# Optimization experiments

Measured on AMD Instinct MI355X. Metric: run time of the kernel, lower is better.

Reference implementation:

```python
"""One hybrid decoder layer with parallel head groups (Hymba-style integration).

The normalised residual stream feeds ONE combined input projection whose columns are
partitioned between two head groups:
  * group A (8 heads x 64): native sparse attention (compressed-block, gathered top-k
    selected-block and sliding-window branches, own K/V per branch, sigmoid gates),
  * group B (512 channels = 8 channel groups x 64): short gated convolution
    y = B * conv_w3(C * h),
and each group has its own SiLU gate path (Mamba-style widening). The gated group
outputs are concatenated and mapped back by ONE output projection, then added to x.

Inputs : x (BATCH, SEQ, D_MODEL) float32; every weight carries a leading DEPTH axis.
Output : (BATCH, SEQ, D_MODEL).
"""
import jax, jax.numpy as jnp
from jax import lax
import numpy as np

D_MODEL = 1024
BATCH = 8
SEQ = 4096
DEPTH = 1

D_MIX = D_MODEL
HEAD_DIM = 64
NSA_HEADS = 8
NSA_KV_HEADS = 2
NSA_GROUP = NSA_HEADS // NSA_KV_HEADS
D_NSA = NSA_HEADS * HEAD_DIM
D_KV = NSA_KV_HEADS * HEAD_DIM
D_CONV = D_MIX - D_NSA
CONV_WIDTH = 3
N_BRANCH = 3
ROPE_THETA = 500000.0
ROT_DIM = HEAD_DIM // 4
CMP_LEN = 32
CMP_STRIDE = 16
CMP_HIDDEN = 2 * HEAD_DIM
SEL_BLOCK = 64
SEL_TOPK = 16
WINDOW = 512
Q_BLOCK = 64
EPS = 1e-6
NEG_INF = -1e30
FORCE_SCORE = 1e9
SPLIT_SIZES = (D_NSA, 6 * D_KV, N_BRANCH * NSA_HEADS, D_NSA, D_CONV, D_CONV, D_CONV, D_CONV)
D_IN = sum(SPLIT_SIZES)
SPLIT_POINTS = tuple(int(v) for v in np.cumsum(SPLIT_SIZES)[:-1])


def rms_norm(x, w):
    xf = x.astype(jnp.float32)
    xf = xf * lax.rsqrt(jnp.mean(xf * xf, axis=-1, keepdims=True) + EPS)
    return (xf * w.astype(jnp.float32)).astype(x.dtype)


def apply_rope(x, pos):
    inv_freq = ROPE_THETA ** (-jnp.arange(0, ROT_DIM, 2, dtype=jnp.float32) / ROT_DIM)
    ang = pos.astype(jnp.float32)[:, None] * inv_freq[None, :]
    cos = jnp.cos(ang)[:, None, :]
    sin = jnp.sin(ang)[:, None, :]
    xr = x[..., :ROT_DIM].astype(jnp.float32)
    x1, x2 = xr[..., :ROT_DIM // 2], xr[..., ROT_DIM // 2:]
    rot = jnp.concatenate([x1 * cos - x2 * sin, x2 * cos + x1 * sin], axis=-1)
    return jnp.concatenate([rot.astype(x.dtype), x[..., ROT_DIM:]], axis=-1)


def masked_softmax(s, mask):
    p = jax.nn.softmax(jnp.where(mask, s, NEG_INF), axis=-1)
    return jnp.where(mask, p, 0.0)


def compress_blocks(kv, pos_emb, w1, b1, w2):
    B_, S_, G_, dh = kv.shape
    halves = kv.reshape(B_, S_ // CMP_STRIDE, CMP_STRIDE, G_, dh)
    blocks = jnp.concatenate([halves[:, :-1], halves[:, 1:]], axis=2)
    blocks = blocks + pos_emb[None, None, :, None, :]
    nc = blocks.shape[1]
    flat = jnp.moveaxis(blocks, 3, 2).reshape(B_, nc, G_, CMP_LEN * dh)
    hid = jax.nn.silu(jnp.einsum('bcgf,fh->bcgh', flat, w1) + b1)
    return jnp.einsum('bcgh,hd->bcgd', hid, w2)


def cmp_sel_overlap(nc, ns):
    cs = jnp.arange(nc) * CMP_STRIDE
    ce = cs + CMP_LEN
    ss = jnp.arange(ns) * SEL_BLOCK
    se = ss + SEL_BLOCK
    ov = jnp.clip(jnp.minimum(ce[:, None], se[None, :]) - jnp.maximum(cs[:, None], ss[None, :]), 0)
    return ov.astype(jnp.float32) / CMP_LEN


def hybrid_layer(x, norm_w, w_in, q_norm_w, k_norm_w, cmp_k_pos, cmp_k_w1, cmp_k_b1, cmp_k_w2,
                 cmp_v_pos, cmp_v_w1, cmp_v_b1, cmp_v_w2, conv_w, conv_b, w_out):
    B_, S_, _ = x.shape
    G, R, dh = NSA_KV_HEADS, NSA_GROUP, HEAD_DIM
    nc = S_ // CMP_STRIDE - 1
    ns = S_ // SEL_BLOCK
    n_sel = min(SEL_TOPK, ns)
    nqb = S_ // Q_BLOCK

    h = rms_norm(x, norm_w)
    proj = jnp.einsum('bsd,de->bse', h, w_in)
    q, kv_all, gate_logits, nsa_z, cv_h, cv_b, cv_c, cv_z = jnp.split(proj, SPLIT_POINTS, axis=-1)

    pos = jnp.arange(S_)
    q = apply_rope(rms_norm(q.reshape(B_, S_, NSA_HEADS, dh), q_norm_w), pos)
    k_c, v_c, k_s, v_s, k_w, v_w = [t.reshape(B_, S_, G, dh) for t in jnp.split(kv_all, 6, axis=-1)]
    cmp_end = jnp.arange(nc) * CMP_STRIDE + (CMP_LEN - 1)
    k_c = apply_rope(rms_norm(compress_blocks(k_c, cmp_k_pos, cmp_k_w1, cmp_k_b1, cmp_k_w2),
                              k_norm_w[0]), cmp_end)
    v_c = compress_blocks(v_c, cmp_v_pos, cmp_v_w1, cmp_v_b1, cmp_v_w2)
    k_s = apply_rope(rms_norm(k_s, k_norm_w[1]), pos)
    k_w = apply_rope(rms_norm(k_w, k_norm_w[2]), pos)
    k_sel_blk = k_s.reshape(B_, ns, SEL_BLOCK, G, dh).transpose(0, 3, 1, 2, 4)
    v_sel_blk = v_s.reshape(B_, ns, SEL_BLOCK, G, dh).transpose(0, 3, 1, 2, 4)
    pad = ((0, 0), (WINDOW, 0), (0, 0), (0, 0))
    k_w_pad = jnp.pad(k_w, pad)
    v_w_pad = jnp.pad(v_w, pad)
    overlap = cmp_sel_overlap(nc, ns)
    scale = HEAD_DIM ** -0.5
    b_ix = jnp.arange(B_)[:, None, None, None]
    g_ix = jnp.arange(G)[None, :, None, None]
    blk = jnp.arange(ns)
    tok_in_blk = jnp.arange(SEL_BLOCK)
    win_off = jnp.arange(Q_BLOCK + WINDOW)

    def query_block(args):
        qb, i = args
        t = i * Q_BLOCK + jnp.arange(Q_BLOCK)
        s_c = jnp.einsum('bgqrd,bcgd->bgqrc', qb, k_c).astype(jnp.float32) * scale
        p_c = masked_softmax(s_c, (cmp_end[None, :] <= t[:, None])[None, None, :, None, :])
        o_cmp = jnp.einsum('bgqrc,bcgd->bgqrd', p_c.astype(v_c.dtype), v_c)
        imp = jnp.einsum('bgqrc,cn->bgqn', p_c, overlap)
        cur = t[:, None] // SEL_BLOCK
        forced = (blk[None, :] == 0) | (blk[None, :] == cur) | (blk[None, :] == cur - 1)
        visible = blk[None, :] * SEL_BLOCK <= t[:, None]
        imp = jnp.where(forced, FORCE_SCORE, jnp.where(visible, imp, -1.0))
        _, idx = lax.top_k(imp, n_sel)
        k_g = k_sel_blk[b_ix, g_ix, idx]
        v_g = v_sel_blk[b_ix, g_ix, idx]
        s_s = jnp.einsum('bgqrd,bgqnld->bgqrnl', qb, k_g).astype(jnp.float32) * scale
        tok = idx[..., None] * SEL_BLOCK + tok_in_blk
        mask_s = tok <= t[None, None, :, None, None]
        n_tok = n_sel * SEL_BLOCK
        p_s = masked_softmax(s_s.reshape(B_, G, Q_BLOCK, R, n_tok),
                             mask_s.reshape(B_, G, Q_BLOCK, 1, n_tok))
        o_slc = jnp.einsum('bgqrm,bgqmd->bgqrd', p_s.astype(v_g.dtype),
                           v_g.reshape(B_, G, Q_BLOCK, n_tok, dh))
        start = i * Q_BLOCK
        k_wb = lax.dynamic_slice_in_dim(k_w_pad, start, Q_BLOCK + WINDOW, axis=1)
        v_wb = lax.dynamic_slice_in_dim(v_w_pad, start, Q_BLOCK + WINDOW, axis=1)
        key_pos = start - WINDOW + win_off
        mask_w = ((key_pos[None, :] <= t[:, None]) & (key_pos[None, :] > t[:, None] - WINDOW)
                  & (key_pos[None, :] >= 0))
        s_w = jnp.einsum('bgqrd,bkgd->bgqrk', qb, k_wb).astype(jnp.float32) * scale
        p_w = masked_softmax(s_w, mask_w[None, None, :, None, :])
        o_win = jnp.einsum('bgqrk,bkgd->bgqrd', p_w.astype(v_wb.dtype), v_wb)
        return o_cmp, o_slc, o_win

    q_blocks = q.reshape(B_, nqb, Q_BLOCK, G, R, dh).transpose(1, 0, 3, 2, 4, 5)
    o_cmp, o_slc, o_win = lax.map(query_block, (q_blocks, jnp.arange(nqb)))

    def unblock(o):
        return o.transpose(1, 0, 3, 2, 4, 5).reshape(B_, S_, NSA_HEADS, dh)

    gates = jax.nn.sigmoid(gate_logits.astype(jnp.float32)).astype(x.dtype)
    gates = gates.reshape(B_, S_, NSA_HEADS, N_BRANCH)
    o_nsa = (gates[..., 0:1] * unblock(o_cmp) + gates[..., 1:2] * unblock(o_slc)
             + gates[..., 2:3] * unblock(o_win))
    o_nsa = o_nsa.reshape(B_, S_, D_NSA) * jax.nn.silu(nsa_z)

    u = cv_c * cv_h
    conv = lax.conv_general_dilated(u, conv_w[:, None, :], window_strides=(1,),
                                    padding=[(CONV_WIDTH - 1, 0)],
                                    dimension_numbers=('NWC', 'WIO', 'NWC'),
                                    feature_group_count=D_CONV) + conv_b
    o_conv = cv_b * conv * jax.nn.silu(cv_z)

    mix = jnp.concatenate([o_nsa, o_conv], axis=-1)
    return x + jnp.einsum('bse,ed->bsd', mix, w_out)


def setup_inputs(seed: int = 0) -> dict:
    key = jax.random.key(seed)
    ks = jax.random.split(key, 17)
    L = DEPTH

    def nrm(k, shape, scale):
        return jax.random.normal(k, shape, jnp.float32) * scale

    f_in = CMP_LEN * HEAD_DIM
    return {
        "x": nrm(ks[0], (BATCH, SEQ, D_MODEL), 1.0),
        "norm_w": 1.0 + nrm(ks[1], (L, D_MODEL), 0.01),
        "w_in": nrm(ks[2], (L, D_MODEL, D_IN), D_MODEL ** -0.5),
        "q_norm_w": 1.0 + nrm(ks[3], (L, HEAD_DIM), 0.01),
        "k_norm_w": 1.0 + nrm(ks[4], (L, N_BRANCH, HEAD_DIM), 0.01),
        "cmp_k_pos": nrm(ks[5], (L, CMP_LEN, HEAD_DIM), 0.02),
        "cmp_k_w1": nrm(ks[6], (L, f_in, CMP_HIDDEN), f_in ** -0.5),
        "cmp_k_b1": nrm(ks[7], (L, CMP_HIDDEN), 0.01),
        "cmp_k_w2": nrm(ks[8], (L, CMP_HIDDEN, HEAD_DIM), CMP_HIDDEN ** -0.5),
        "cmp_v_pos": nrm(ks[9], (L, CMP_LEN, HEAD_DIM), 0.02),
        "cmp_v_w1": nrm(ks[10], (L, f_in, CMP_HIDDEN), f_in ** -0.5),
        "cmp_v_b1": nrm(ks[11], (L, CMP_HIDDEN), 0.01),
        "cmp_v_w2": nrm(ks[12], (L, CMP_HIDDEN, HEAD_DIM), CMP_HIDDEN ** -0.5),
        "conv_w": nrm(ks[13], (L, CONV_WIDTH, D_CONV), CONV_WIDTH ** -0.5),
        "conv_b": nrm(ks[14], (L, D_CONV), 0.01),
        "w_out": nrm(ks[15], (L, D_MIX, D_MODEL), D_MIX ** -0.5),
    }


def reference(x, norm_w, w_in, q_norm_w, k_norm_w, cmp_k_pos, cmp_k_w1, cmp_k_b1, cmp_k_w2,
              cmp_v_pos, cmp_v_w1, cmp_v_b1, cmp_v_w2, conv_w, conv_b, w_out):
    for l in range(DEPTH):
        x = hybrid_layer(x, norm_w[l], w_in[l], q_norm_w[l], k_norm_w[l], cmp_k_pos[l],
                         cmp_k_w1[l], cmp_k_b1[l], cmp_k_w2[l], cmp_v_pos[l], cmp_v_w1[l],
                         cmp_v_b1[l], cmp_v_w2[l], conv_w[l], conv_b[l], w_out[l])
    return x
```

## Files before the change

kernel.hip:

```cpp
#include <hip/hip_runtime.h>
#include <hip/hip_cooperative_groups.h>
#include <cstdio>
#include <cstdint>
namespace cg = cooperative_groups;

#ifndef FUSED
#define FUSED 1
#endif
#define REP0 1
#define REP1 1
#define REP2 1
#define REP3 1
#define REP4 1

#define DI __device__ __forceinline__
typedef unsigned short u16;
using bf16x8 = __attribute__((ext_vector_type(8))) short;
using s16x4 = __attribute__((ext_vector_type(4))) short;
using f32x4 = __attribute__((ext_vector_type(4))) float;
using f32x16 = __attribute__((ext_vector_type(16))) float;
using u32x4 = __attribute__((ext_vector_type(4))) unsigned;
using u32x2 = __attribute__((ext_vector_type(2))) unsigned;
typedef __bf16 bf2_t __attribute__((ext_vector_type(2)));
typedef float fl2_t __attribute__((ext_vector_type(2)));
// ... 284 lines not shown
          for (int n = 0; n < 4; ++n) {
            float4 o; o.x = xv[mm][n].x + acc[m][n][0]; o.y = xv[mm][n].y + acc[m][n][1]; o.z = xv[mm][n].z + acc[m][n][2]; o.w = xv[mm][n].w + acc[m][n][3];
            *(float4*)(p.out + ro + n * 16) = o;
          }
        }
        __builtin_amdgcn_sched_barrier(0);
      }
    } else {
      const int b = m0 >> 12;
      const int tb = rbase & 4095;
      if (cb < 1280) {
        const int seg = cb >> 6;
        const int which = seg < 8 ? -1 : ((seg - 8) >> 1);
        const int g = seg < 8 ? (seg >> 2) : ((seg - 8) & 1);
        const bool need_norm = (seg < 8) || which == 2 || which == 4;
        const float* nw = seg < 8 ? p.q_norm_w : (p.k_norm_w + (which == 2 ? 64 : 128));
        float w[16];
#pragma unroll
        for (int k = 0; k < 16; ++k) w[k] = need_norm ? nw[(k >> 3) * 32 + fq * 8 + (k & 7)] : 1.0f;
        const float qs = seg < 8 ? QSCALE : 1.0f;
#pragma unroll
        for (int m = 0; m < 8; ++m) {
          const int t = tb + m * 16 + fr;
          const int lrow = wr * 128 + m * 16 + fr;
          const float r = *(const float*)(smem + G_RS + lrow * 4);
          float v[16];
#pragma unroll
          for (int k = 0; k < 16; ++k) v[k] = acc[m][(k >> 3) * 2 + ((k & 7) >> 2)][k & 3] * r;
          if (need_norm) {
            float ss = 0.f;
#pragma unroll
            for (int k = 0; k < 16; ++k) ss += v[k] * v[k];
            ss += __shfl_xor(ss, 16); ss += __shfl_xor(ss, 32);
            const float rr = rsqrtf(ss * (1.0f / 64.f) + EPS);
#pragma unroll
            for (int k = 0; k < 16; ++k) v[k] = v[k] * rr * w[k];
            const float4* rp = (const float4*)(smem + G_ROPE + lrow * 64);
            const float4 c01 = rp[0], c23 = rp[1], c45 = rp[2], c67 = rp[3];
            const float cc[8] = {c01.x, c01.z, c23.x, c23.z, c45.x, c45.z, c67.x, c67.z};
            const float sn[8] = {c01.y, c01.w, c23.y, c23.w, c45.y, c45.w, c67.y, c67.w};
#pragma unroll
            for (int e = 0; e < 8; ++e) {
              const float pr = __shfl_xor(v[e], 16);
              const float rot = (fq == 0) ? (v[e] * cc[e] - pr * sn[e]) : (v[e] * cc[e] + pr * sn[e]);
              v[e] = (fq < 2) ? rot : v[e];
            }
#pragma unroll
            for (int k = 0; k < 16; ++k) v[k] *= qs;
          }
          if (which == 3 || which == 5) {
            int lz = 0; asm volatile("" : "+v"(lz));
            u16* vt = (which == 3 ? ws_Vst(p) : ws_Vwt(p)) + (size_t)((b * 2 + g) * 64 + (t >> 6)) * 4096 + lz;
            const int fqx = fq + lz, key = (t & 63) + lz;
#pragma unroll
            for (int k = 0; k < 16; ++k) vt[vimg_off((k >> 3) * 32 + fqx * 8 + (k & 7), key)] = f2bf(v[k]);
          } else {
            u16* dst;
            if (seg < 8) dst = ws_Q(p) + ((size_t)((b * 2 + g) * 4096 + t) * 4 + (seg & 3)) * 64;
            else { u16* buf = which == 0 ? ws_kcraw(p) : which == 1 ? ws_vcraw(p) : which == 2 ? ws_Ks(p) : ws_Kw(p); dst = buf + ((size_t)(b * 2 + g) * 4096 + t) * 64; }
            const bool img = which >= 2;
#pragma unroll
            for (int n2 = 0; n2 < 2; ++n2) {
              u32x4 o;
#pragma unroll
              for (int e = 0; e < 4; ++e) o[e] = cvtpk(v[n2 * 8 + 2 * e], v[n2 * 8 + 2 * e + 1]);
              const int d0 = n2 * 32 + fq * 8;
              const int off = img ? (((d0 >> 3) ^ (((t & 63) >> 1) & 7)) * 8) : d0;
              *(u32x4*)(dst + off) = o;
            }
          }
          __builtin_amdgcn_sched_barrier(0);
        }
      } else {
#pragma unroll
        for (int m = 0; m < 8; ++m) {
          const size_t row = rbase + m * 16 + fr;
          const float r = *(const float*)(smem + G_RS + (wr * 128 + m * 16 + fr) * 4);
#pragma unroll
          for (int n2 = 0; n2 < 2; ++n2) {
            const int c8 = cb + n2 * 32 + fq * 8;
            if (c8 >= DIN) continue;
            float v[8];
#pragma unroll
            for (int e = 0; e < 8; ++e) v[e] = acc[m][n2 * 2 + (e >> 2)][e & 3] * r;
            if (c8 < 1304) {
              float4 o0, o1;
              o0.x = sigmoidf_(v[0]); o0.y = sigmoidf_(v[1]); o0.z = sigmoidf_(v[2]); o0.w = sigmoidf_(v[3]);
              o1.x = sigmoidf_(v[4]); o1.y = sigmoidf_(v[5]); o1.z = sigmoidf_(v[6]); o1.w = sigmoidf_(v[7]);
              float* gp = ws_gates(p) + row * 24 + (c8 - 1280);
              *(float4*)gp = o0; *(float4*)(gp + 4) = o1;
            } else if (c8 < 1816) {
              u32x4 o;
#pragma unroll
              for (int e = 0; e < 4; ++e) o[e] = cvtpk(siluf_(v[2 * e]), siluf_(v[2 * e + 1]));
              *(u32x4*)(ws_zs(p) + row * 512 + (c8 - 1304)) = o;
            } else {
              u32x4 o;
#pragma unroll
              for (int e = 0; e < 4; ++e) o[e] = cvtpk(v[2 * e], v[2 * e + 1]);
              *(u32x4*)(ws_cvb(p) + row * 2048 + (c8 - 1816)) = o;
            }
          }
          __builtin_amdgcn_sched_barrier(0);
        }
      }
    }
#pragma unroll
    for (int m = 0; m < 8; ++m)
#pragma unroll
      for (int n = 0; n < 4; ++n) acc[m][n] = f32x4{0.f, 0.f, 0.f, 0.f};
  }
}

__device__ void phase_cmp_conv(const Params& p, char* smem, int bid, int nb) {
  int tid_ = threadIdx.x; asm volatile("" : "+v"(tid_));
  const int tid = tid_, lane = tid & 63, wid = __builtin_amdgcn_readfirstlane(tid >> 6), fr = lane & 15, fq = lane >> 4;
  float* part = (float*)smem;
  char* hl = smem + 8 * 16 * 132 * 4;
  float* outl = (float*)(hl + 2 * 4352);
  for (int job = bid; job < 256; job += nb) {
    const int which = wid >> 2, w4 = wid & 3, bg = job >> 4, ct = job & 15;
    const u16* raw = (which ? ws_vcraw(p) : ws_kcraw(p)) + (size_t)bg * 4096 * 64;
    const u16* w1T = which ? ws_w1vT(p) : ws_w1kT(p);
    const u16* w2T = which ? ws_w2vT(p) : ws_w2kT(p);
    const float* b1 = which ? p.cv_b1 : p.ck_b1;
    f32x4 acc[8];
#pragma unroll
    for (int n = 0; n < 8; ++n) acc[n] = f32x4{0.f, 0.f, 0.f, 0.f};
    const int c = ct * 16 + fr;
    const int ht = tid & 255, rrow = ht >> 4, c8 = (ht & 15) * 8;
    float bias[8];
#pragma unroll
    for (int e = 0; e < 8; ++e) {
      float bsum = b1[c8 + e];
#pragma unroll
      for (int ch = 0; ch < 8; ++ch) bsum += ws_ckpart(p)[(which * 8 + ch) * 128 + c8 + e];
      bias[e] = bsum;
    }
    bf16x8 w2f[4];
#pragma unroll
    for (int ks = 0; ks < 4; ++ks) w2f[ks] = *(const bf16x8*)(w2T + (size_t)(w4 * 16 + fr) * 128 + ks * 32 + fq * 8);
    const int orow = ht >> 4, d4 = (ht & 15) * 4;
    const int cc = ct * 16 + orow;
    float nwv[4], nwp[4]; float2 csv[4];
    {
      int pos = cc * 16 + 31; pos = pos > 4095 ? 4095 : pos;
#pragma unroll
      for (int e = 0; e < 4; ++e) {
        const int d = d4 + e;
        nwv[e] = p.k_norm_w[d]; nwp[e] = p.k_norm_w[d ^ 8];
        csv[e] = *(const float2*)(ws_rope(p) + ((size_t)pos * 8 + (d & 7)) * 2);
      }
    }
#pragma unroll 4
    for (int k16 = 0; k16 < 16; ++k16) {
      const int ks = w4 * 16 + k16;
      const int l = ks >> 1, d0 = (ks & 1) * 32 + fq * 8;
      int tt = c * 16 + l; tt = tt > 4095 ? 4095 : tt;
      const bf16x8 a = *(const bf16x8*)(raw + (size_t)tt * 64 + d0);
#pragma unroll
      for (int n = 0; n < 8; ++n) {
        const bf16x8 bb = *(const bf16x8*)(w1T + (size_t)(n * 16 + fr) * 2048 + ks * 32 + fq * 8);
        acc[n] = MFMA16(a, bb, acc[n]);
      }
    }
#pragma unroll
    for (int n = 0; n < 8; ++n)
#pragma unroll
      for (int j = 0; j < 4; ++j) part[(wid * 16 + fq * 4 + j) * 132 + n * 16 + fr] = acc[n][j];
    __syncthreads();
    {
      float sum[8];
#pragma unroll
      for (int e = 0; e < 8; ++e) sum[e] = bias[e];
#pragma unroll
      for (int w = 0; w < 4; ++w) {
        const float4 v0 = *(const float4*)(part + ((which * 4 + w) * 16 + rrow) * 132 + c8), v1 = *(const float4*)(part + ((which * 4 + w) * 16 + rrow) * 132 + c8 + 4);
        sum[0] += v0.x; sum[1] += v0.y; sum[2] += v0.z; sum[3] += v0.w; sum[4] += v1.x; sum[5] += v1.y; sum[6] += v1.z; sum[7] += v1.w;
      }
      u32x4 o;
#pragma unroll
      for (int e = 0; e < 4; ++e) o[e] = cvtpk(siluf_(sum[2 * e]), siluf_(sum[2 * e + 1]));
      *(u32x4*)(hl + which * 4352 + rrow * 272 + c8 * 2) = o;
    }
    __syncthreads();
    {
      f32x4 o2 = f32x4{0.f, 0.f, 0.f, 0.f};
#pragma unroll
      for (int ks = 0; ks < 4; ++ks) {
        const bf16x8 a = *(const bf16x8*)(hl + which * 4352 + fr * 272 + (ks * 32 + fq * 8) * 2);
        o2 = MFMA16(a, w2f[ks], o2);
      }
#pragma unroll
      for (int j = 0; j < 4; ++j) outl[which * 1088 + (fq * 4 + j) * 68 + w4 * 16 + fr] = o2[j];
    }
    __syncthreads();
    {
      const float* ol = outl + which * 1088;
      const float4 v = *(const float4*)(ol + orow * 68 + d4);
      if (which == 0) {
        float ss = v.x * v.x + v.y * v.y + v.z * v.z + v.w * v.w;
        ss += __shfl_xor(ss, 1); ss += __shfl_xor(ss, 2); ss += __shfl_xor(ss, 4); ss += __shfl_xor(ss, 8);
        const float rr = rsqrtf(ss * (1.0f / 64.f) + EPS);
        float o[4] = {v.x * rr * nwv[0], v.y * rr * nwv[1], v.z * rr * nwv[2], v.w * rr * nwv[3]};
        if (d4 < 16) {
#pragma unroll
          for (int e = 0; e < 4; ++e) {
            const int d = d4 + e, dp = d ^ 8;
            const float pr = ol[orow * 68 + dp] * rr * nwp[e];
            o[e] = (d < 8) ? (o[e] * csv[e].x - pr * csv[e].y) : (o[e] * csv[e].x + pr * csv[e].y);
          }
        }
        u32x2 ov; ov[0] = cvtpk(o[0], o[1]); ov[1] = cvtpk(o[2], o[3]);
        if (cc >= 255) { ov[0] = 0u; ov[1] = 0u; }
        *(u32x2*)(ws_Kc(p) + (size_t)(bg * 4 + (cc >> 6)) * 4096 + kimg_off(cc & 63, d4)) = ov;
      } else {
        const float z = (cc >= 255) ? 0.f : 1.f;
        u16* vt = ws_Vct(p) + (size_t)(bg * 4 + (cc >> 6)) * 4096;
        vt[vimg_off(d4 + 0, cc & 63)] = f2bf(v.x * z); vt[vimg_off(d4 + 1, cc & 63)] = f2bf(v.y * z);
        vt[vimg_off(d4 + 2, cc & 63)] = f2bf(v.z * z); vt[vimg_off(d4 + 3, cc & 63)] = f2bf(v.w * z);
      }
    }
    __syncthreads();
  }
  const int gw = bid * 8 + wid, nw = nb * 8;
  for (int chunk = gw; chunk < 2048; chunk += nw) {
    const int r0 = chunk * 16, t0 = r0 & 4095;
    const int ch = lane * 8;
    float cw0[8], cw1[8], cw2[8], cbv[8], u1[8], u2[8];
#pragma unroll
    for (int e = 0; e < 8; ++e) { cw0[e] = p.conv_w[ch + e]; cw1[e] = p.conv_w[512 + ch + e]; cw2[e] = p.conv_w[1024 + ch + e]; cbv[e] = p.conv_b[ch + e]; u1[e] = 0.f; u2[e] = 0.f; }
    if (t0 > 0) {
#pragma unroll
      for (int q = 0; q < 2; ++q) {
        const u16* rp = ws_cvb(p) + (size_t)(r0 - 2 + q) * 2048 + ch;
        const u32x4 hv = *(const u32x4*)(rp), cv = *(const u32x4*)(rp + 1024);
#pragma unroll
        for (int e = 0; e < 4; ++e) {
          const float ua = bflo(hv[e]) * bflo(cv[e]), ub = bfhi(hv[e]) * bfhi(cv[e]);
          if (q == 0) { u2[2 * e] = ua; u2[2 * e + 1] = ub; } else { u1[2 * e] = ua; u1[2 * e + 1] = ub; }
        }
      }
    }
#pragma unroll 4
    for (int rr = 0; rr < 16; ++rr) {
      const u16* rp = ws_cvb(p) + (size_t)(r0 + rr) * 2048 + ch;
      const u32x4 hv = *(const u32x4*)(rp), bv = *(const u32x4*)(rp + 512), cv = *(const u32x4*)(rp + 1024), zv = *(const u32x4*)(rp + 1536);
      u32x4 ov;
#pragma unroll
      for (int e = 0; e < 4; ++e) {
        const float ua = bflo(hv[e]) * bflo(cv[e]), ub = bfhi(hv[e]) * bfhi(cv[e]);
        const float ca = cw0[2 * e] * u2[2 * e] + cw1[2 * e] * u1[2 * e] + cw2[2 * e] * ua + cbv[2 * e];
        const float cbb = cw0[2 * e + 1] * u2[2 * e + 1] + cw1[2 * e + 1] * u1[2 * e + 1] + cw2[2 * e + 1] * ub + cbv[2 * e + 1];
        const float oa = bflo(bv[e]) * ca * siluf_(bflo(zv[e]));
        const float ob = bfhi(bv[e]) * cbb * siluf_(bfhi(zv[e]));
        ov[e] = cvtpk(oa, ob);
        u2[2 * e] = u1[2 * e]; u2[2 * e + 1] = u1[2 * e + 1]; u1[2 * e] = ua; u1[2 * e + 1] = ub;
      }
      *(u32x4*)(ws_mix(p) + (size_t)(r0 + rr) * LDK + 512 + ch) = ov;
    }
  }
}

constexpr int AT_NST = 5, AT_KB = 8192, AT_BUF = 16384;
constexpr int AT_F = AT_NST * AT_BUF, AT_IMPA = AT_F, AT_IMPB = AT_IMPA + 64 * 65 * 4, AT_VAL = AT_IMPA;
constexpr int AT_SELM = AT_F + 8 * 8192, AT_UNIT = AT_SELM + 512, AT_END = AT_UNIT + 16;
static_assert(AT_END <= SMEM_BYTES, "attention LDS layout exceeds the dynamic LDS size");

__device__ void phase_attn(const Params& p, char* smem, int bid, int nb, int rep) {
  int tid_ = threadIdx.x; asm volatile("" : "+v"(tid_));
  const int tid = tid_, lane = tid & 63, wid = __builtin_amdgcn_readfirstlane(tid >> 6), c32 = lane & 31, h = lane >> 5;
  const float NINF = -__builtin_inff();
  float* impa = (float*)(smem + AT_IMPA);
  float* impb = (float*)(smem + AT_IMPB);
  float* vals = (float*)(smem + AT_VAL);
  unsigned* selm = (unsigned*)(smem + AT_SELM);
  volatile int* s_unit = (volatile int*)(smem + AT_UNIT);
  const unsigned lds0 = (unsigned)(uintptr_t)smem;
  while (true) {
    if (tid == 0) *s_unit = (int)atomicAdd(ws_counter(p) + rep, 1u);
    __syncthreads();
    const int u = __builtin_amdgcn_readfirstlane(*s_unit);
    __syncthreads();
    if (u >= 1024) break;
    const int i = 63 - (u >> 4), bg = u & 15, b = bg >> 1, g = bg & 1;
    const int tl = wid * 8 + (c32 >> 2), hd = c32 & 3;
    const int t = i * 64 + tl;
    const u16* qrow = ws_Q(p) + ((size_t)(bg * 4096 + i * 64) * 4 + wid * 32 + c32) * 64;
    bf16x8 qf[4];
#pragma unroll
    for (int ks = 0; ks < 4; ++ks) qf[ks] = *(const bf16x8*)(qrow + ks * 16 + h * 8);
    const float* gp = ws_gates(p) + (size_t)(b * 4096 + t) * 24 + (g * 4 + hd) * 3;
    const float g0 = gp[0], g1 = gp[1], g2 = gp[2];
    asm volatile("" :: "v"(qf[0]), "v"(qf[1]), "v"(qf[2]), "v"(qf[3]), "v"(g0), "v"(g1), "v"(g2));
    const int ntc = (4 * i + 2) / 64 + 1, nsl = i + 1, nwin = (i < 8 ? i : 8) + 1;
    const int NT = 2 * ntc + nsl + nwin;
    const bool need_sel = i >= 16;

    f32x16 O0, O1;
#pragma unroll
    for (int r = 0; r < 16; ++r) { O0[r] = 0.f; O1[r] = 0.f; }
    float* fl = (float*)(smem + AT_F + wid * 8192) + lane;
    float m_run = NINF, l_run = 0.f, inv_l = 0.f;
    bool kill_o = false;
    unsigned sel_lo = 0xffffffffu, sel_hi = 0xffffffffu;
#define TILE_PTRS(n, kp, vp) do { \
      if ((n) < 2 * ntc) { const int tt_ = (n) < ntc ? (n) : (n) - ntc; kp = ws_Kc(p) + (size_t)(bg * 4 + tt_) * 4096; vp = ws_Vct(p) + (size_t)(bg * 4 + tt_) * 4096; } \
      else if ((n) < 2 * ntc + nsl) { const int j_ = (n) - 2 * ntc; kp = ws_Ks(p) + ((size_t)bg * 4096 + j_ * 64) * 64; vp = ws_Vst(p) + (size_t)(bg * 64 + j_) * 4096; } \
      else { const int j_ = i - nwin + 1 + ((n) - 2 * ntc - nsl); kp = ws_Kw(p) + ((size_t)bg * 4096 + j_ * 64) * 64; vp = ws_Vwt(p) + (size_t)(bg * 64 + j_) * 4096; } } while (0)
#define TISSUE(n, st_) do { const u16 *kp_, *vp_; TILE_PTRS(n, kp_, vp_); \
      const unsigned d_ = (unsigned)__builtin_amdgcn_readfirstlane((int)(lds0 + (st_) * AT_BUF + wid * 1024)); \
      glds16(kp_ + tid * 8, d_); glds16(vp_ + tid * 8, d_ + AT_KB); } while (0)
    {
      const int npre = NT < AT_NST - 1 ? NT : AT_NST - 1;
      for (int n = 0; n < npre; ++n) TISSUE(n, n);
    }
    int st_cur = 0, st_iss = AT_NST - 1;
    const int ksw = (c32 >> 1) & 7;
    for (int n = 0; n < NT; ++n) {
      {
        const int rem = NT - 1 - n;
        if (rem >= 3) WAIT_VM(6); else if (rem == 2) WAIT_VM(4); else if (rem == 1) WAIT_VM(2); else WAIT_VM(0);
        __builtin_amdgcn_s_barrier();
        if (n + AT_NST - 1 < NT) TISSUE(n + AT_NST - 1, st_iss);
      }
      int mode, base, lo, hi;
      bool full = false, lane_on = true;
      if (n < 2 * ntc) { mode = n < ntc ? 0 : 1; base = (n < ntc ? n : n - ntc) * 64; lo = -1; hi = (t - 31) >> 4; }
      else if (n < 2 * ntc + nsl) { const int j = n - 2 * ntc; mode = 2; base = j * 64; const unsigned bit = j < 32 ? (sel_lo >> j) & 1u : (sel_hi >> (j - 32)) & 1u; lo = -1; hi = bit ? t : -1; full = j < i; lane_on = bit != 0u; }
      else { const int j = i - nwin + 1 + (n - 2 * ntc - nsl); mode = 3; base = j * 64; lo = t - 512; hi = t; full = (j < i) && (j > i - 8); }
      const int lo_rel = lo - (base + 4 * h), hi_rel = hi - (base + 4 * h);
      const char* kb = smem + st_cur * AT_BUF;
      const char* vb = kb + AT_KB;
      st_cur = st_cur == AT_NST - 1 ? 0 : st_cur + 1; st_iss = st_iss == AT_NST - 1 ? 0 : st_iss + 1;
      f32x16 S0, S1;
#pragma unroll
      for (int r = 0; r < 16; ++r) { S0[r] = 0.f; S1[r] = 0.f; }
#pragma unroll
      for (int ks = 0; ks < 4; ++ks) {
        const bf16x8 k0 = *(const bf16x8*)(kb + c32 * 128 + (((ks * 2 + h) ^ ksw) * 16));
        const bf16x8 k1 = *(const bf16x8*)(kb + (32 + c32) * 128 + (((ks * 2 + h) ^ ksw) * 16));
        S0 = MFMA32(k0, qf[ks], S0);
        S1 = MFMA32(k1, qf[ks], S1);
      }
      __builtin_amdgcn_sched_group_barrier(0x100, 8, 0);
      __builtin_amdgcn_sched_group_barrier(0x008, 8, 0);
      bf16x8 vfa[4];
#pragma unroll
      for (int kk = 0; kk < 2; ++kk)
#pragma unroll
        for (int dr = 0; dr < 2; ++dr) vfa[kk * 2 + dr] = *(const bf16x8*)(vb + (32 * dr + c32) * 128 + (((2 * kk + h) ^ ksw) * 16));
      __builtin_amdgcn_sched_group_barrier(0x100, 4, 0);
#define ATT_BODY(MASKED) do { \
      if (MASKED) { \
        _Pragma("unroll") for (int r = 0; r < 16; ++r) { \
          const int off = (r & 3) + 8 * (r >> 2); \
          S0[r] = (off > lo_rel && off <= hi_rel) ? S0[r] : NINF; \
          S1[r] = (off + 32 > lo_rel && off + 32 <= hi_rel) ? S1[r] : NINF; \
        } \
      } \
      float alpha = 1.0f; \
      if (mode != 1) { \
        float mx = fmaxf(fmaxf(S0[0], S0[1]), S1[0]); \
        mx = fmaxf(fmaxf(mx, S1[1]), S0[2]); \
        _Pragma("unroll") for (int r = 2; r < 16; r += 2) { \
          if (r > 2) mx = fmaxf(fmaxf(mx, S0[r]), S1[r - 1]); \
          mx = fmaxf(fmaxf(mx, S0[r + 1]), S1[r]); \
        } \
        mx = fmaxf(mx, S1[15]); \
        if (!(MASKED) && !lane_on) mx = NINF; \
        mx = fmaxf(mx, __shfl_xor(mx, 32)); \
        const bool mv = (mx - m_run) > 8.0f;     \
        alpha = mv ? __builtin_amdgcn_exp2f(m_run - mx) : 1.0f; \
        m_run = mv ? mx : m_run; \
        l_run *= alpha; \
      } \
      if (kill_o) alpha = 0.f;                   \
      kill_o = false; \
      _Pragma("unroll") for (int r = 0; r < 16; ++r) { O0[r] *= alpha; O1[r] *= alpha; } \
      { \
        const float m_use = (m_run == NINF) ? 0.f : m_run; \
        const float msub = (!(MASKED) && !lane_on) ? __builtin_inff() : m_use; \
        float ps0 = 0.f, ps1 = 0.f; \
        _Pragma("unroll") for (int r = 0; r < 16; ++r) { S0[r] = __builtin_amdgcn_exp2f(S0[r] - msub); S1[r] = __builtin_amdgcn_exp2f(S1[r] - msub); ps0 += S0[r]; ps1 += S1[r]; } \
        if (mode != 1) l_run += ps0 + ps1; \
      } \
      _Pragma("unroll") for (int kk = 0; kk < 4; ++kk) {         \
        const int kr = kk >> 1, sp = kk & 1; \
        u32x4 pw; \
        _Pragma("unroll") for (int e = 0; e < 4; ++e) { \
          const float a0 = kr ? S1[8 * sp + 2 * e] : S0[8 * sp + 2 * e]; \
          const float a1 = kr ? S1[8 * sp + 2 * e + 1] : S0[8 * sp + 2 * e + 1]; \
          pw[e] = cvtpk(a0, a1); \
        } \
        const bf16x8 pf = __builtin_bit_cast(bf16x8, pw); \
        _Pragma("unroll") for (int dr = 0; dr < 2; ++dr) { \
          const bf16x8 vf = kk < 2 ? vfa[(kk & 1) * 2 + dr] : *(const bf16x8*)(vb + (32 * dr + c32) * 128 + (((2 * kk + h) ^ ksw) * 16)); \
          if (dr == 0) O0 = MFMA32(vf, pf, O0); else O1 = MFMA32(vf, pf, O1); \
        } \
      } \
      if ((MASKED) && mode == 1 && need_sel) {               \
        const int tt = base >> 6; \
        _Pragma("unroll") for (int kr = 0; kr < 2; ++kr) \
          _Pragma("unroll") for (int rg = 0; rg < 4; ++rg) { \
            float pv[4]; \
            _Pragma("unroll") for (int e = 0; e < 4; ++e) { \
              float v = (kr ? S1[rg * 4 + e] : S0[rg * 4 + e]) * inv_l; \
              v += __shfl_xor(v, 1); v += __shfl_xor(v, 2); \
              pv[e] = v; \
            } \
            if (hd == 0) { \
              const int nblk = tt * 16 + 8 * kr + 2 * rg + h; \
              impa[tl * 65 + nblk] = pv[0] + pv[1] + pv[2] + 0.5f * pv[3]; \
              impb[tl * 65 + nblk] = 0.5f * pv[3]; \
            } \
          } \
      } } while (0)
      if (full) ATT_BODY(false); else ATT_BODY(true);
#undef ATT_BODY
      if (n == ntc - 1) {
        const float lt = l_run + __shfl_xor(l_run, 32);
        inv_l = lt > 0.f ? 1.0f / lt : 0.f;
        kill_o = true;
      } else if (n == 2 * ntc - 1) {
        if (need_sel) {
          __syncthreads();
          const int tk = tid >> 3, nb0 = (tid & 7) * 8;
          float myv[8];
#pragma unroll
          for (int e = 0; e < 8; ++e) {
            const int nn = nb0 + e;
            const bool forced = (nn == 0) || (nn == i) || (nn == i - 1);
            float v = -1.0f;
            if (nn <= i) v = impa[tk * 65 + nn] + (nn > 0 ? impb[tk * 65 + nn - 1] : 0.f);
            if (forced) v = 1e9f;
            myv[e] = v;
            vals[tk * 65 + nn] = v;
          }
          __syncthreads();
          int cnt[8];
#pragma unroll
          for (int e = 0; e < 8; ++e) cnt[e] = 0;
          for (int mm = 0; mm < 64; ++mm) {
            const float vm = vals[tk * 65 + mm];
#pragma unroll
            for (int e = 0; e < 8; ++e) cnt[e] += (vm > myv[e] || (vm == myv[e] && mm < nb0 + e)) ? 1 : 0;
          }
          unsigned bits = 0;
#pragma unroll
          for (int e = 0; e < 8; ++e) bits |= (cnt[e] < 16 ? 1u : 0u) << e;
          unsigned wlo = (tid & 7) < 4 ? bits << (8 * (tid & 7)) : 0u;
          unsigned whi = (tid & 7) >= 4 ? bits << (8 * ((tid & 7) - 4)) : 0u;
          wlo |= __shfl_xor(wlo, 1); wlo |= __shfl_xor(wlo, 2); wlo |= __shfl_xor(wlo, 4);
          whi |= __shfl_xor(whi, 1); whi |= __shfl_xor(whi, 2); whi |= __shfl_xor(whi, 4);
          if ((tid & 7) == 0) { selm[tk * 2] = wlo; selm[tk * 2 + 1] = whi; }
          __syncthreads();
          sel_lo = selm[tl * 2]; sel_hi = selm[tl * 2 + 1];
        }
        {
          const float wgt = g0 * inv_l;
#pragma unroll
          for (int r = 0; r < 16; ++r) { fl[r * 64] = wgt * O0[r]; fl[(16 + r) * 64] = wgt * O1[r]; }
          m_run = NINF; l_run = 0.f; kill_o = true;
        }
      } else if (n == 2 * ntc + nsl - 1) {
        const float lt = l_run + __shfl_xor(l_run, 32);
        const float wgt = g1 * (lt > 0.f ? 1.0f / lt : 0.f);
#pragma unroll
        for (int r = 0; r < 16; ++r) { fl[r * 64] += wgt * O0[r]; fl[(16 + r) * 64] += wgt * O1[r]; }
        m_run = NINF; l_run = 0.f; kill_o = true;
      }
    }
#undef TILE_PTRS
#undef TISSUE
    {
      const float lt = l_run + __shfl_xor(l_run, 32);
      const float wgt = g2 * (lt > 0.f ? 1.0f / lt : 0.f);
      const size_t rowo = (size_t)(b * 4096 + t);
      const u16* zp = ws_zs(p) + rowo * 512 + (g * 4 + hd) * 64;
      u16* mp = ws_mix(p) + rowo * LDK + (g * 4 + hd) * 64;
#pragma unroll
      for (int dr = 0; dr < 2; ++dr)
#pragma unroll
        for (int rg = 0; rg < 4; ++rg) {
          const int d = 32 * dr + 8 * rg + 4 * h;
          const u32x2 zv = *(const u32x2*)(zp + d);
          const float f0 = fl[(dr * 16 + rg * 4 + 0) * 64] + wgt * (dr ? O1[rg * 4 + 0] : O0[rg * 4 + 0]);
          const float f1 = fl[(dr * 16 + rg * 4 + 1) * 64] + wgt * (dr ? O1[rg * 4 + 1] : O0[rg * 4 + 1]);
          const float f2 = fl[(dr * 16 + rg * 4 + 2) * 64] + wgt * (dr ? O1[rg * 4 + 2] : O0[rg * 4 + 2]);
          const float f3 = fl[(dr * 16 + rg * 4 + 3) * 64] + wgt * (dr ? O1[rg * 4 + 3] : O0[rg * 4 + 3]);
          u32x2 o;
          o[0] = cvtpk(f0 * bflo(zv[0]), f1 * bfhi(zv[0]));
          o[1] = cvtpk(f2 * bflo(zv[1]), f3 * bfhi(zv[1]));
          *(u32x2*)(mp + d) = o;
        }
    }
  }
}

#if FUSED
extern "C" __global__ void __launch_bounds__(NTHREADS) hybrid_fwd(Params p) {
  extern __shared__ __attribute__((aligned(16))) char smem[];
  cg::grid_group grid = cg::this_grid();
  const int bid = blockIdx.x, nb = gridDim.x;
  for (int r = 0; r < REP0; ++r) { phase_prep(p, smem, bid, nb); grid.sync(); }
  for (int r = 0; r < REP1; ++r) { gemm_phase<0>(p, smem, bid, nb); grid.sync(); }
  for (int r = 0; r < REP2; ++r) { phase_cmp_conv(p, smem, bid, nb); grid.sync(); }
  for (int r = 0; r < REP3; ++r) { phase_attn(p, smem, bid, nb, r); grid.sync(); }
  for (int r = 0; r < REP4; ++r) { gemm_phase<1>(p, smem, bid, nb); }
}
#else
template <int PH>
__global__ void __launch_bounds__(NTHREADS) phase_kernel(Params p) {
  extern __shared__ __attribute__((aligned(16))) char smem[];
  const int bid = blockIdx.x, nb = gridDim.x;
  if constexpr (PH == 0) phase_prep(p, smem, bid, nb);
  if constexpr (PH == 1) gemm_phase<0>(p, smem, bid, nb);
  if constexpr (PH == 2) phase_cmp_conv(p, smem, bid, nb);
  if constexpr (PH == 3) phase_attn(p, smem, bid, nb, 0);
  if constexpr (PH == 4) gemm_phase<1>(p, smem, bid, nb);
}
#endif

extern "C" void kernel_launch(void* const* d_in, const int* in_sizes, int n_in, void* d_out, int out_size, void* d_ws, size_t ws_size, hipStream_t stream) {
  Params p{};
  p.x = (const float*)d_in[0]; p.norm_w = (const float*)d_in[1]; p.w_in = (const float*)d_in[2]; p.q_norm_w = (const float*)d_in[3];
  p.k_norm_w = (const float*)d_in[4]; p.ck_pos = (const float*)d_in[5]; p.ck_w1 = (const float*)d_in[6]; p.ck_b1 = (const float*)d_in[7];
  p.ck_w2 = (const float*)d_in[8]; p.cv_pos = (const float*)d_in[9]; p.cv_w1 = (const float*)d_in[10]; p.cv_b1 = (const float*)d_in[11];
  p.cv_w2 = (const float*)d_in[12]; p.conv_w = (const float*)d_in[13]; p.conv_b = (const float*)d_in[14]; p.w_out = (const float*)d_in[15];
  p.out = (float*)d_out;
  p.ws = (char*)d_ws;
  const size_t off = WS_TOTAL;
  if (off > ws_size) { fprintf(stderr, "kernel_launch: workspace too small (%zu > %zu)\n", off, ws_size); return; }

#if FUSED
  static int grid_blocks = 0;
  if (!grid_blocks) {
    int dev = 0, cus = 0, per_cu = 0;
    hipGetDevice(&dev);
    hipDeviceGetAttribute(&cus, hipDeviceAttributeMultiprocessorCount, dev);
    hipFuncSetAttribute((const void*)hybrid_fwd, hipFuncAttributeMaxDynamicSharedMemorySize, SMEM_BYTES);
    hipOccupancyMaxActiveBlocksPerMultiprocessor(&per_cu, (const void*)hybrid_fwd, NTHREADS, SMEM_BYTES);
    if (per_cu < 1) per_cu = 1;
    grid_blocks = cus * per_cu;
  }
  void* args[] = {&p};
  hipError_t e = hipLaunchCooperativeKernel((const void*)hybrid_fwd, dim3(grid_blocks), dim3(NTHREADS), args, SMEM_BYTES, stream);
  if (e != hipSuccess) fprintf(stderr, "cooperative launch failed: %s (grid %d)\n", hipGetErrorString(e), grid_blocks);
#else
  static int attr_set = 0;
  if (!attr_set) {
    (void)hipFuncSetAttribute((const void*)phase_kernel<0>, hipFuncAttributeMaxDynamicSharedMemorySize, SMEM_BYTES);
    (void)hipFuncSetAttribute((const void*)phase_kernel<1>, hipFuncAttributeMaxDynamicSharedMemorySize, SMEM_BYTES);
    (void)hipFuncSetAttribute((const void*)phase_kernel<2>, hipFuncAttributeMaxDynamicSharedMemorySize, SMEM_BYTES);
    (void)hipFuncSetAttribute((const void*)phase_kernel<3>, hipFuncAttributeMaxDynamicSharedMemorySize, SMEM_BYTES);
    (void)hipFuncSetAttribute((const void*)phase_kernel<4>, hipFuncAttributeMaxDynamicSharedMemorySize, SMEM_BYTES);
    attr_set = 1;
  }
  const int G = 256;
  phase_kernel<0><<<G, NTHREADS, SMEM_BYTES, stream>>>(p);
  phase_kernel<1><<<G, NTHREADS, SMEM_BYTES, stream>>>(p);
  phase_kernel<2><<<G, NTHREADS, SMEM_BYTES, stream>>>(p);
  phase_kernel<3><<<G, NTHREADS, SMEM_BYTES, stream>>>(p);
  phase_kernel<4><<<G, NTHREADS, SMEM_BYTES, stream>>>(p);
#endif
}
```

Measured before the change: 1.092 ms.

## Use lagged max rescaling so softmax exp overlaps PV MFMAs in attention

Restructures the online softmax so each tile's exponentials use the previous running max. The max and rescale factor are computed afterwards from the exponentiated values, and the rescale is deferred to the next tile's output accumulator. This takes the max reduction and cross-lane shuffle off the path between the QK and PV matrix multiplies. The exp, pack and PV MFMA work is then split into two halves with explicit scheduling barriers so VALU and MFMA interleave. The risk is overflow in exp when scores grow well past the stale max, which is bounded by the 256x threshold check, plus changed numerics near branch boundaries.

```diff
diff --git a/kernel.hip b/kernel.hip
--- a/kernel.hip
+++ b/kernel.hip
@@ -610,7 +610,7 @@
     for (int r = 0; r < 16; ++r) { O0[r] = 0.f; O1[r] = 0.f; }
     float* fl = (float*)(smem + AT_F + wid * 8192) + lane;
     float m_run = NINF, l_run = 0.f, inv_l = 0.f;
-    bool kill_o = false;
+    float oscale = 1.0f;
     unsigned sel_lo = 0xffffffffu, sel_hi = 0xffffffffu;
 #define TILE_PTRS(n, kp, vp) do { \
       if ((n) < 2 * ntc) { const int tt_ = (n) < ntc ? (n) : (n) - ntc; kp = ws_Kc(p) + (size_t)(bg * 4 + tt_) * 4096; vp = ws_Vct(p) + (size_t)(bg * 4 + tt_) * 4096; } \
@@ -638,28 +638,24 @@
       else if (n < 2 * ntc + nsl) { const int j = n - 2 * ntc; mode = 2; base = j * 64; const unsigned bit = j < 32 ? (sel_lo >> j) & 1u : (sel_hi >> (j - 32)) & 1u; lo = -1; hi = bit ? t : -1; full = j < i; lane_on = bit != 0u; }
       else { const int j = i - nwin + 1 + (n - 2 * ntc - nsl); mode = 3; base = j * 64; lo = t - 512; hi = t; full = (j < i) && (j > i - 8); }
       const int lo_rel = lo - (base + 4 * h), hi_rel = hi - (base + 4 * h);
+#pragma unroll
+      for (int r = 0; r < 16; ++r) { O0[r] *= oscale; O1[r] *= oscale; }
       const char* kb = smem + st_cur * AT_BUF;
       const char* vb = kb + AT_KB;
       st_cur = st_cur == AT_NST - 1 ? 0 : st_cur + 1; st_iss = st_iss == AT_NST - 1 ? 0 : st_iss + 1;
       f32x16 S0, S1;
-#pragma unroll
-      for (int r = 0; r < 16; ++r) { S0[r] = 0.f; S1[r] = 0.f; }
-#pragma unroll
-      for (int ks = 0; ks < 4; ++ks) {
-        const bf16x8 k0 = *(const bf16x8*)(kb + c32 * 128 + (((ks * 2 + h) ^ ksw) * 16));
-        const bf16x8 k1 = *(const bf16x8*)(kb + (32 + c32) * 128 + (((ks * 2 + h) ^ ksw) * 16));
-        S0 = MFMA32(k0, qf[ks], S0);
-        S1 = MFMA32(k1, qf[ks], S1);
-      }
-      __builtin_amdgcn_sched_group_barrier(0x100, 8, 0);
-      __builtin_amdgcn_sched_group_barrier(0x008, 8, 0);
-      bf16x8 vfa[4];
-#pragma unroll
-      for (int kk = 0; kk < 2; ++kk)
-#pragma unroll
-        for (int dr = 0; dr < 2; ++dr) vfa[kk * 2 + dr] = *(const bf16x8*)(vb + (32 * dr + c32) * 128 + (((2 * kk + h) ^ ksw) * 16));
-      __builtin_amdgcn_sched_group_barrier(0x100, 4, 0);
 #define ATT_BODY(MASKED) do { \
+      _Pragma("unroll") for (int r = 0; r < 16; ++r) { S0[r] = 0.f; S1[r] = 0.f; } \
+      { \
+        bf16x8 kf0[4], kf1[4]; \
+        _Pragma("unroll") for (int ks = 0; ks < 4; ++ks) { \
+          kf0[ks] = *(const bf16x8*)(kb + c32 * 128 + (((ks * 2 + h) ^ ksw) * 16)); \
+          kf1[ks] = *(const bf16x8*)(kb + (32 + c32) * 128 + (((ks * 2 + h) ^ ksw) * 16)); \
+        } \
+        _Pragma("unroll") for (int ks = 0; ks < 4; ++ks) S0 = MFMA32(kf0[ks], qf[ks], S0);     \
+        _Pragma("unroll") for (int ks = 0; ks < 4; ++ks) S1 = MFMA32(kf1[ks], qf[ks], S1); \
+      } \
+        \
       if (MASKED) { \
         _Pragma("unroll") for (int r = 0; r < 16; ++r) { \
           const int off = (r & 3) + 8 * (r >> 2); \
@@ -667,45 +663,47 @@
           S1[r] = (off + 32 > lo_rel && off + 32 <= hi_rel) ? S1[r] : NINF; \
         } \
       } \
-      float alpha = 1.0f; \
+      const float m_use = (m_run == NINF) ? 0.f : m_run; \
+      const float msub = (!(MASKED) && !lane_on) ? __builtin_inff() : m_use; \
+      float ps0 = 0.f, ps1 = 0.f; \
+      bf16x8 vfa[4]; \
+      _Pragma("unroll") for (int kk = 0; kk < 2; ++kk) \
+        _Pragma("unroll") for (int dr = 0; dr < 2; ++dr) vfa[kk * 2 + dr] = *(const bf16x8*)(vb + (32 * dr + c32) * 128 + (((2 * kk + h) ^ ksw) * 16)); \
+      _Pragma("unroll") for (int r = 0; r < 16; ++r) { S0[r] = __builtin_amdgcn_exp2f(S0[r] - msub); ps0 += S0[r]; } \
+      _Pragma("unroll") for (int kk = 0; kk < 2; ++kk) { \
+        u32x4 pw; \
+        _Pragma("unroll") for (int e = 0; e < 4; ++e) pw[e] = cvtpk(S0[8 * kk + 2 * e], S0[8 * kk + 2 * e + 1]); \
+        const bf16x8 pf = __builtin_bit_cast(bf16x8, pw); \
+        O0 = MFMA32(vfa[kk * 2], pf, O0); O1 = MFMA32(vfa[kk * 2 + 1], pf, O1); \
+      } \
+      __builtin_amdgcn_sched_group_barrier(0x100, 12, 0);     \
+      __builtin_amdgcn_sched_group_barrier(0x008, 4, 0);      \
+      _Pragma("unroll") for (int q_ = 0; q_ < 4; ++q_) { __builtin_amdgcn_sched_group_barrier(0x008, 1, 0); __builtin_amdgcn_sched_group_barrier(0x002, 9, 0); }     \
+      __builtin_amdgcn_sched_barrier(0); \
+      _Pragma("unroll") for (int r = 0; r < 16; ++r) { S1[r] = __builtin_amdgcn_exp2f(S1[r] - msub); ps1 += S1[r]; } \
+      _Pragma("unroll") for (int kk = 0; kk < 2; ++kk) { \
+        u32x4 pw; \
+        _Pragma("unroll") for (int e = 0; e < 4; ++e) pw[e] = cvtpk(S1[8 * kk + 2 * e], S1[8 * kk + 2 * e + 1]); \
+        const bf16x8 pf = __builtin_bit_cast(bf16x8, pw); \
+        const bf16x8 va0 = *(const bf16x8*)(vb + c32 * 128 + (((2 * (kk + 2) + h) ^ ksw) * 16)), va1 = *(const bf16x8*)(vb + (32 + c32) * 128 + (((2 * (kk + 2) + h) ^ ksw) * 16)); \
+        O0 = MFMA32(va0, pf, O0); O1 = MFMA32(va1, pf, O1); \
+      } \
+      __builtin_amdgcn_sched_barrier(0); \
+      oscale = 1.0f; \
       if (mode != 1) { \
-        float mx = fmaxf(fmaxf(S0[0], S0[1]), S1[0]); \
-        mx = fmaxf(fmaxf(mx, S1[1]), S0[2]); \
+        float mxp = fmaxf(fmaxf(S0[0], S0[1]), S1[0]); \
+        mxp = fmaxf(fmaxf(mxp, S1[1]), S0[2]); \
         _Pragma("unroll") for (int r = 2; r < 16; r += 2) { \
-          if (r > 2) mx = fmaxf(fmaxf(mx, S0[r]), S1[r - 1]); \
-          mx = fmaxf(fmaxf(mx, S0[r + 1]), S1[r]); \
+          if (r > 2) mxp = fmaxf(fmaxf(mxp, S0[r]), S1[r - 1]); \
+          mxp = fmaxf(fmaxf(mxp, S0[r + 1]), S1[r]); \
         } \
-        mx = fmaxf(mx, S1[15]); \
-        if (!(MASKED) && !lane_on) mx = NINF; \
-        mx = fmaxf(mx, __shfl_xor(mx, 32)); \
-        const bool mv = (mx - m_run) > 8.0f;     \
-        alpha = mv ? __builtin_amdgcn_exp2f(m_run - mx) : 1.0f; \
-        m_run = mv ? mx : m_run; \
-        l_run *= alpha; \
-      } \
-      if (kill_o) alpha = 0.f;                   \
-      kill_o = false; \
-      _Pragma("unroll") for (int r = 0; r < 16; ++r) { O0[r] *= alpha; O1[r] *= alpha; } \
-      { \
-        const float m_use = (m_run == NINF) ? 0.f : m_run; \
-        const float msub = (!(MASKED) && !lane_on) ? __builtin_inff() : m_use; \
-        float ps0 = 0.f, ps1 = 0.f; \
-        _Pragma("unroll") for (int r = 0; r < 16; ++r) { S0[r] = __builtin_amdgcn_exp2f(S0[r] - msub); S1[r] = __builtin_amdgcn_exp2f(S1[r] - msub); ps0 += S0[r]; ps1 += S1[r]; } \
-        if (mode != 1) l_run += ps0 + ps1; \
-      } \
-      _Pragma("unroll") for (int kk = 0; kk < 4; ++kk) {         \
-        const int kr = kk >> 1, sp = kk & 1; \
-        u32x4 pw; \
-        _Pragma("unroll") for (int e = 0; e < 4; ++e) { \
-          const float a0 = kr ? S1[8 * sp + 2 * e] : S0[8 * sp + 2 * e]; \
-          const float a1 = kr ? S1[8 * sp + 2 * e + 1] : S0[8 * sp + 2 * e + 1]; \
-          pw[e] = cvtpk(a0, a1); \
-        } \
-        const bf16x8 pf = __builtin_bit_cast(bf16x8, pw); \
-        _Pragma("unroll") for (int dr = 0; dr < 2; ++dr) { \
-          const bf16x8 vf = kk < 2 ? vfa[(kk & 1) * 2 + dr] : *(const bf16x8*)(vb + (32 * dr + c32) * 128 + (((2 * kk + h) ^ ksw) * 16)); \
-          if (dr == 0) O0 = MFMA32(vf, pf, O0); else O1 = MFMA32(vf, pf, O1); \
-        } \
+        mxp = fmaxf(mxp, S1[15]); \
+        mxp = fmaxf(mxp, __shfl_xor(mxp, 32));            \
+        const bool mv = (m_run == NINF) ? (mxp > 0.f) : (mxp > 256.0f); \
+        const float alpha = mv ? __builtin_amdgcn_rcpf(mxp) : 1.0f; \
+        m_run = mv ? (m_use + __builtin_amdgcn_logf(mxp)) : m_run; \
+        l_run = (l_run + ps0 + ps1) * alpha; \
+        oscale = alpha; \
       } \
       if ((MASKED) && mode == 1 && need_sel) {               \
         const int tt = base >> 6; \
@@ -729,7 +727,7 @@
       if (n == ntc - 1) {
         const float lt = l_run + __shfl_xor(l_run, 32);
         inv_l = lt > 0.f ? 1.0f / lt : 0.f;
-        kill_o = true;
+        oscale = 0.f;
       } else if (n == 2 * ntc - 1) {
         if (need_sel) {
           __syncthreads();
@@ -766,24 +764,24 @@
           sel_lo = selm[tl * 2]; sel_hi = selm[tl * 2 + 1];
         }
         {
-          const float wgt = g0 * inv_l;
+          const float wgt = g0 * inv_l * oscale;
 #pragma unroll
           for (int r = 0; r < 16; ++r) { fl[r * 64] = wgt * O0[r]; fl[(16 + r) * 64] = wgt * O1[r]; }
-          m_run = NINF; l_run = 0.f; kill_o = true;
+          m_run = NINF; l_run = 0.f; oscale = 0.f;
         }
       } else if (n == 2 * ntc + nsl - 1) {
         const float lt = l_run + __shfl_xor(l_run, 32);
-        const float wgt = g1 * (lt > 0.f ? 1.0f / lt : 0.f);
+        const float wgt = g1 * (lt > 0.f ? 1.0f / lt : 0.f) * oscale;
 #pragma unroll
         for (int r = 0; r < 16; ++r) { fl[r * 64] += wgt * O0[r]; fl[(16 + r) * 64] += wgt * O1[r]; }
-        m_run = NINF; l_run = 0.f; kill_o = true;
+        m_run = NINF; l_run = 0.f; oscale = 0.f;
       }
     }
 #undef TILE_PTRS
 #undef TISSUE
     {
       const float lt = l_run + __shfl_xor(l_run, 32);
-      const float wgt = g2 * (lt > 0.f ? 1.0f / lt : 0.f);
+      const float wgt = g2 * (lt > 0.f ? 1.0f / lt : 0.f) * oscale;
       const size_t rowo = (size_t)(b * 4096 + t);
       const u16* zp = ws_zs(p) + rowo * 512 + (g * 4 + hd) * 64;
       u16* mp = ws_mix(p) + rowo * LDK + (g * 4 + hd) * 64;
```

Result: no change. 1.088 ms (-0.3%).
